# Kernel tuning notes

Hardware: AMD Instinct MI355X
Metric: run time of the kernel (lower is better)

## Reference

```python
"""Hybrid bidirectional encoder block with parallel head groups (Hymba-style).

One layer:
  h  = RMSNorm(x)
  z  = h @ W_in                       -> [q | k | v | u] column partition
  ya = 2-D neighbourhood attention(q, k, v)   (16 heads x 64, QK-norm, 2-D rel-pos bias)
  ys = bidirectional S5 (u)           (64 channel groups x 16, 64-dim complex state per group) + GELU + GLU
  x  = x + concat(RMSNorm(ya), RMSNorm(ys)) @ W_out
  x  = x + SwiGLU(RMSNorm(x))

Inputs: x [BATCH, SEQ, D_MODEL] float32 plus per-layer parameters stacked on a leading DEPTH axis.
Output: [BATCH, SEQ, D_MODEL].
"""
import math
import jax, jax.numpy as jnp
from jax import lax

D_MODEL = 2048
BATCH = 4
SEQ = 4096
DEPTH = 1

GRID_W = 64
WIN_H = 8
WIN_W = 16
ATTN_WIDTH = D_MODEL // 2
SSM_WIDTH = D_MODEL - ATTN_WIDTH
MIX_WIDTH = ATTN_WIDTH + SSM_WIDTH
HEAD_DIM = 64
N_HEADS = ATTN_WIDTH // HEAD_DIM
SSM_GROUP_CH = 16
SSM_GROUPS = SSM_WIDTH // SSM_GROUP_CH
SSM_STATE = 64
N_DIRS = 2
D_FF = ((8 * D_MODEL + 3 * 256 - 1) // (3 * 256)) * 256
IN_WIDTH = 3 * ATTN_WIDTH + SSM_WIDTH
RMS_EPS = 1e-6
NEG_INF = -1e30


def rmsnorm(x, g):
    xf = x.astype(jnp.float32)
    y = xf * lax.rsqrt(jnp.mean(xf * xf, axis=-1, keepdims=True) + RMS_EPS)
    return (y * g.astype(jnp.float32)).astype(x.dtype)


def neighbourhood_attention(q, k, v, q_gain, k_gain, rpb):
    """q,k,v: [B, S, H, Dh]; rpb: [H, 2*WIN_H-1, 2*WIN_W-1]. Returns [B, S, H*Dh]."""
    b, s, h, dh = q.shape
    rows = s // GRID_W
    kh = min(WIN_H, rows)
    q = rmsnorm(q, q_gain)
    k = rmsnorm(k, k_gain)
    qg = q.reshape(b, rows, GRID_W, h, dh)
    kg = k.reshape(b, rows, GRID_W, h, dh)
    vg = v.reshape(b, rows, GRID_W, h, dh)
    r_idx = jnp.arange(rows)
    row_start = jnp.clip(r_idx - kh // 2, 0, rows - kh)
    key_rows = row_start[:, None] + jnp.arange(kh)[None, :]
    k_blk = kg[:, key_rows]
    v_blk = vg[:, key_rows]
    c_idx = jnp.arange(GRID_W)
    col_start = jnp.clip(c_idx - WIN_W // 2, 0, GRID_W - WIN_W)
    col_in = (c_idx[None, :] >= col_start[:, None]) & (c_idx[None, :] < col_start[:, None] + WIN_W)
    dr_idx = key_rows - r_idx[:, None] + (WIN_H - 1)
    dc_idx = jnp.clip(c_idx[None, :] - c_idx[:, None], -(WIN_W - 1), WIN_W - 1) + (WIN_W - 1)
    bias = rpb[:, dr_idx[:, None, :, None], dc_idx[None, :, None, :]].astype(jnp.float32)
    scale = 1.0 / math.sqrt(dh)
    scores = jnp.einsum('brqhd,brikhd->bhrqik', qg, k_blk).astype(jnp.float32) * scale
    scores = jnp.where(col_in[None, None, None, :, None, :], scores + bias[None], NEG_INF)
    p = jax.nn.softmax(scores.reshape(b, h, rows, GRID_W, kh * GRID_W), axis=-1)
    p = p.reshape(b, h, rows, GRID_W, kh, GRID_W).astype(v.dtype)
    out = jnp.einsum('bhrqik,brikhd->brqhd', p, v_blk)
    return out.reshape(b, s, h * dh)


def _linear_recurrence(e1, e2):
    a1, b1 = e1
    a2, b2 = e2
    return a2 * a1, a2 * b1 + b2


def s5_bidirectional(u, a_re, a_im, b_re, b_im, c_re, c_im, log_step, d_skip, w_glu, b_glu):
    """u: [B, S, SSM_WIDTH]. a_*: [2, G, P]; b_*: [2, G, P, C]; c_*: [2, G, C, P];
    log_step: [2, G]; d_skip: [SSM_WIDTH]; w_glu: [SSM_WIDTH, SSM_WIDTH]; b_glu: [SSM_WIDTH]."""
    b, s, _ = u.shape
    ug = u.astype(jnp.float32).reshape(b, s, SSM_GROUPS, SSM_GROUP_CH)
    uc = lax.complex(ug, jnp.zeros_like(ug))
    y = jnp.zeros_like(ug)
    for d in range(N_DIRS):
        lam = lax.complex(jnp.minimum(a_re[d].astype(jnp.float32), -1e-4), a_im[d].astype(jnp.float32))
        dt = jnp.exp(log_step[d].astype(jnp.float32))[:, None]
        lam_bar = jnp.exp(lam * dt)
        b_mat = lax.complex(b_re[d].astype(jnp.float32), b_im[d].astype(jnp.float32))
        b_bar = ((lam_bar - 1.0) / lam)[:, :, None] * b_mat
        c_mat = lax.complex(c_re[d].astype(jnp.float32), c_im[d].astype(jnp.float32))
        bu = jnp.einsum('bsgc,gpc->bsgp', uc, b_bar)
        a_seq = jnp.broadcast_to(lam_bar[None, None], (1, s, SSM_GROUPS, SSM_STATE))
        _, states = lax.associative_scan(_linear_recurrence, (a_seq, bu), reverse=(d == 1), axis=1)
        y = y + jnp.real(jnp.einsum('bsgp,gcp->bsgc', states, c_mat))
    y = y.reshape(b, s, SSM_WIDTH) + d_skip.astype(jnp.float32) * ug.reshape(b, s, SSM_WIDTH)
    y = jax.nn.gelu(y.astype(u.dtype))
    return y * jax.nn.sigmoid(y @ w_glu + b_glu)


def setup_inputs(seed: int = 0) -> dict:
    key = jax.random.key(seed)
    ks = jax.random.split(key, 24)
    f32 = jnp.float32
    L, G, P, C = DEPTH, SSM_GROUPS, SSM_STATE, SSM_GROUP_CH
    nrm = lambda k, shp, sc: jax.random.normal(k, shp, f32) * sc
    a_im_base = jnp.pi * jnp.arange(P, dtype=f32)
    return {
        "x": jax.random.normal(ks[0], (BATCH, SEQ, D_MODEL), f32),
        "g_mix": 1.0 + nrm(ks[1], (L, D_MODEL), 0.05),
        "w_in": nrm(ks[2], (L, D_MODEL, IN_WIDTH), D_MODEL ** -0.5),
        "q_gain": 1.0 + nrm(ks[3], (L, HEAD_DIM), 0.05),
        "k_gain": 1.0 + nrm(ks[4], (L, HEAD_DIM), 0.05),
        "rpb": nrm(ks[5], (L, N_HEADS, 2 * WIN_H - 1, 2 * WIN_W - 1), 0.5),
        "ssm_a_re": -0.5 + nrm(ks[6], (L, N_DIRS, G, P), 0.01),
        "ssm_a_im": a_im_base + nrm(ks[7], (L, N_DIRS, G, P), 0.01),
        "ssm_b_re": nrm(ks[8], (L, N_DIRS, G, P, C), (2 * C) ** -0.5),
        "ssm_b_im": nrm(ks[9], (L, N_DIRS, G, P, C), (2 * C) ** -0.5),
        "ssm_c_re": nrm(ks[10], (L, N_DIRS, G, C, P), (2 * P) ** -0.5),
        "ssm_c_im": nrm(ks[11], (L, N_DIRS, G, C, P), (2 * P) ** -0.5),
        "ssm_log_step": jax.random.uniform(ks[12], (L, N_DIRS, G), f32, math.log(1e-3), math.log(1e-1)),
        "ssm_d": nrm(ks[13], (L, SSM_WIDTH), 1.0),
        "w_glu": nrm(ks[14], (L, SSM_WIDTH, SSM_WIDTH), SSM_WIDTH ** -0.5),
        "b_glu": nrm(ks[15], (L, SSM_WIDTH), 0.02),
        "g_out_attn": 1.0 + nrm(ks[16], (L, ATTN_WIDTH), 0.05),
        "g_out_ssm": 1.0 + nrm(ks[17], (L, SSM_WIDTH), 0.05),
        "w_out": nrm(ks[18], (L, MIX_WIDTH, D_MODEL), MIX_WIDTH ** -0.5),
        "g_ffn": 1.0 + nrm(ks[19], (L, D_MODEL), 0.05),
        "w_ffn_gate": nrm(ks[20], (L, D_MODEL, D_FF), D_MODEL ** -0.5),
        "w_ffn_up": nrm(ks[21], (L, D_MODEL, D_FF), D_MODEL ** -0.5),
        "w_ffn_down": nrm(ks[22], (L, D_FF, D_MODEL), D_FF ** -0.5),
    }


def reference(x, g_mix, w_in, q_gain, k_gain, rpb, ssm_a_re, ssm_a_im, ssm_b_re, ssm_b_im,
              ssm_c_re, ssm_c_im, ssm_log_step, ssm_d, w_glu, b_glu, g_out_attn, g_out_ssm,
              w_out, g_ffn, w_ffn_gate, w_ffn_up, w_ffn_down):
    b, s, _ = x.shape
    for l in range(DEPTH):
        h = rmsnorm(x, g_mix[l])
        z = h @ w_in[l]
        q, k, v, u = jnp.split(z, [ATTN_WIDTH, 2 * ATTN_WIDTH, 3 * ATTN_WIDTH], axis=-1)
        q = q.reshape(b, s, N_HEADS, HEAD_DIM)
        k = k.reshape(b, s, N_HEADS, HEAD_DIM)
        v = v.reshape(b, s, N_HEADS, HEAD_DIM)
        ya = neighbourhood_attention(q, k, v, q_gain[l], k_gain[l], rpb[l])
        ys = s5_bidirectional(u, ssm_a_re[l], ssm_a_im[l], ssm_b_re[l], ssm_b_im[l],
                              ssm_c_re[l], ssm_c_im[l], ssm_log_step[l], ssm_d[l],
                              w_glu[l], b_glu[l])
        y = jnp.concatenate([rmsnorm(ya, g_out_attn[l]), rmsnorm(ys, g_out_ssm[l])], axis=-1)
        x = x + y @ w_out[l]
        h = rmsnorm(x, g_ffn[l])
        x = x + (jax.nn.silu(h @ w_ffn_gate[l]) * (h @ w_ffn_up[l])) @ w_ffn_down[l]
    return x
```

## Files before the change

### kernel.hip

```cpp
#include <hip/hip_runtime.h>
#include <cstdio>
#include <cstdint>

#define DUP_PHASE (-1)
#ifndef MK_N_LAUNCHES
#define MK_N_LAUNCHES 1
#endif

#define GAS __attribute__((address_space(1)))
#define LAS __attribute__((address_space(3)))
typedef unsigned short bf16_t;
typedef short bf16x8 __attribute__((ext_vector_type(8)));
typedef short s16x4 __attribute__((ext_vector_type(4)));
typedef float f32x4 __attribute__((ext_vector_type(4)));
typedef float f32x2 __attribute__((ext_vector_type(2)));
typedef unsigned u32x4 __attribute__((ext_vector_type(4)));
typedef unsigned u32x2 __attribute__((ext_vector_type(2)));
typedef int i32x4 __attribute__((ext_vector_type(4)));

constexpr int BATCH = 4, SEQ = 4096, DM = 2048, M = BATCH * SEQ;
constexpr int AW = 1024, SW = 1024, NH = 16, HD = 64, NQKV = 3 * AW, INW = 4096, DFF = 5632;
constexpr int GRIDW = 64, NROWS = SEQ / GRIDW;
constexpr int SG = 64, SC = 16, SP = 64;
constexpr int CL = 32, NCH = SEQ / CL, RCH = M / CL;
constexpr int KS5 = CL * SC + 256;
constexpr float RMS_EPS = 1e-6f;
constexpr int NPHASE = 7;

constexpr size_t MiB = 1u << 20;
constexpr size_t WS_CTL = 0, CTL_ZERO_BYTES = 65536;
constexpr size_t WS_WIN = 1 * MiB, WS_WGLU = 17 * MiB, WS_WOUT = 19 * MiB, WS_WGU = 27 * MiB, WS_WD = 71 * MiB;
constexpr size_t WS_WST = 93 * MiB, WS_KB = 109 * MiB, WS_WO = 111 * MiB, WS_LAML = 157 * MiB;
constexpr size_t WS_XN = 158 * MiB;
constexpr size_t WS_BIG = 222 * MiB;
constexpr size_t WS_A5 = WS_BIG + 96 * MiB, WS_E = WS_BIG + 144 * MiB;
constexpr size_t WS_YAYS = 398 * MiB, WS_SSQ = 462 * MiB, WS_YG = 464 * MiB, WS_WQ = WS_YG, WS_END = 496 * MiB;
constexpr size_t WS_SSQA16 = WS_SSQ, WS_SSQA = WS_SSQ + 1 * MiB, WS_SSQS4 = WS_SSQA + 65536, WS_SSQX8 = WS_SSQS4 + 4 * 65536, WS_SSQ0 = WS_SSQX8 + 8 * 65536, WS_SB = WS_SSQ0 + 65536, WS_FAX = WS_SB + 65536;
static_assert(2 * DFF * 4 <= 65536 && WS_FAX + 65536 <= WS_YG, "ssq");
constexpr int CW_BAR = 4096;
static_assert((size_t)(CW_BAR + 3456) * 4 <= CTL_ZERO_BYTES, "ctl");

constexpr int RING_BYTES = 131072;
constexpr int MISC_OFF = 143360;
constexpr int LDS_BYTES = 147456;

__device__ __forceinline__ unsigned cvt_pk_bf16(float lo, float hi) { unsigned r; asm volatile("v_cvt_pk_bf16_f32 %0, %1, %2" : "=v"(r) : "v"(lo), "v"(hi)); return r; }
__device__ __forceinline__ float bf_lo(unsigned w) { return __uint_as_float(w << 16); }
__device__ __forceinline__ float bf_hi(unsigned w) { return __uint_as_float(w & 0xffff0000u); }
__device__ __forceinline__ float fast_rcp(float x) { return __builtin_amdgcn_rcpf(x); }
__device__ __forceinline__ float fast_exp2(float x) { return __builtin_amdgcn_exp2f(x); }
__device__ __forceinline__ float sigmoidf_(float x) { return fast_rcp(1.0f + fast_exp2(-1.44269504089f * x)); }
__device__ __forceinline__ float gelu_tanh(float x) { const float t = x * (1.0f + 0.044715f * x * x); return x * fast_rcp(1.0f + fast_exp2(-2.30220818f * t)); }
__device__ __forceinline__ float wave_sum(float v) {
#pragma unroll
    for (int o = 1; o < 64; o <<= 1) v += __shfl_xor(v, o);
    return v;
}

namespace pg8 {
constexpr int BM = 256, BK = 64, HALF = 128, HTB = HALF * BK * 2, NXCD = 8, WGM = 8;
__host__ __device__ __forceinline__ int lds_byte(int r, int c) { const int st = (r >> 4) * 2 + (c >> 5), rr = r & 15, cc = c & 31, ob = rr * 64 + cc * 2; return st * 1024 + (ob ^ (((ob >> 9) & 1) << 5)); }
__host__ __device__ __forceinline__ void stage_rc(int b, int& R, int& C) { const int st = b / 1024, sb = b % 1024, swz = sb ^ (((sb >> 9) & 1) << 5); R = (st >> 1) * 16 + swz / 64; C = (st & 1) * 32 + (swz % 64) / 2; }
__host__ __device__ __forceinline__ int perm32(int rho) { const int n = rho >> 4, i = rho & 15; return 8 * (i >> 2) + 4 * n + (i & 3); }

struct Unit { int pm, pn, g, kh; };
struct Gemm { const bf16_t* A; const bf16_t* Bt; int lda, ldb, K; size_t sA, sB; const bf16_t* Bt2; };

struct StaticOrder {
    int nM, nN, nwg, G, c;
    __device__ void init(int M_, int N_, int G_, int c_) { nM = M_ / BM; nN = N_ / BM; nwg = nM * nN; G = G_; c = c_; }
    __device__ bool next(int i, Unit& u) const {
        const long L = (long)i * G + c; if (L >= nwg) return false;
        int wgid = (int)L; { const int q = nwg / NXCD, r = nwg % NXCD, xcd = wgid % NXCD, off = wgid / NXCD; wgid = (xcd < r ? xcd * (q + 1) : r * (q + 1) + (xcd - r) * q) + off; }
        const int nig = WGM * nN, gid = wgid / nig, fm = gid * WGM, gsz = (nM - fm) < WGM ? (nM - fm) : WGM;
        u.pm = fm + ((wgid % nig) % gsz); u.pn = (wgid % nig) / gsz; u.g = 0; u.kh = 0; return true;
    }
};
struct SplitKOrder {
    StaticOrder so;
    __device__ bool next(int i, Unit& u) const { if (!so.next(i >> 1, u)) return false; u.kh = i & 1; return true; }
};
struct ListOrder {
    int n; Unit u0, u1;
    __device__ bool next(int i, Unit& u) const { if (i >= n) return false; u = i == 0 ? u0 : u1; return true; }
};
struct BatchOrder {
    int nM, nN, nwg, G, c;
    __device__ void init(int nM_, int nN_, int nb, int G_, int c_) { nM = nM_; nN = nN_; nwg = nM * nN * nb; G = G_; c = c_; }
    __device__ bool next(int i, Unit& u) const {
        const long L = (long)i * G + c; if (L >= nwg) return false;
        const int l = (int)L; u.pn = l % nN; u.pm = (l / nN) % nM; u.g = (l / (nN * nM)) % SG; u.kh = 0; return true;
    }
};

__device__ __forceinline__ f32x4 mma16(bf16x8 a, bf16x8 b, f32x4 c) { return __builtin_amdgcn_mfma_f32_16x16x32_bf16(a, b, c, 0, 0, 0); }
__device__ __forceinline__ i32x4 mma16(bf16x8 a, bf16x8 b, i32x4 c) { return __builtin_amdgcn_mfma_i32_16x16x64_i8(__builtin_bit_cast(i32x4, a), __builtin_bit_cast(i32x4, b), c, 0, 0, 0); }
template <class Epi, class Sched>
__device__ __forceinline__ void gemm_phase(LAS unsigned char* lds, const Gemm g, const Sched& S, const Epi& E) {
    int tid = threadIdx.x; asm volatile("" : "+v"(tid));
    const int wid = __builtin_amdgcn_readfirstlane(tid >> 6), lane = tid & 63, wr = wid >> 2, wc = wid & 3, fr = lane & 15, fq = lane >> 4;
    const int K = g.K, nt = K / BK;
    unsigned voffA[2], voffB[2], voffT[2], voffS[2];
#pragma unroll
    for (int i = 0; i < 2; ++i) { int R, C; stage_rc(tid * 16 + i * 8192, R, C); const int Rb = Epi::PERM ? ((R & ~31) + perm32(R & 31)) : R;
        voffA[i] = (unsigned)(R * g.lda + C) * 2u; voffB[i] = (unsigned)(Rb * g.ldb + C) * 2u;
        voffT[i] = (unsigned)((((Rb >> 4) - (C >> 4) + 3) * 256 + (Rb & 15) * 16 + (C & 15)) * 2); voffS[i] = (unsigned)(Rb * 256 + C) * 2u; }
    const size_t kstep = (size_t)(BK * 2);
    const size_t hstepA = (size_t)HALF * g.lda * 2, hstepB = (size_t)HALF * g.ldb * 2;
    const unsigned ldsw = (unsigned)wid * 1024u;
    const int aoff = lds_byte(wr * 64 + fr, fq * 8), boff = lds_byte(wc * 32 + fr, fq * 8);
#define PG8_SA(b, h) (((b) * 2 + (h)) * HTB)
#define PG8_SB(b, h) ((4 + (b) * 2 + (h)) * HTB)
#define PG8_STAGE(bufoff, gbase, voff) do { _Pragma("unroll") for (int _i = 0; _i < 2; ++_i) \
        __builtin_amdgcn_global_load_lds((const unsigned*)((const char*)(gbase) + (voff)[_i]), (LAS unsigned*)(lds + (bufoff) + ldsw + _i * 8192), 16, 0, 0); } while (0)
#define PG8_LDA(dst, b, h) do { _Pragma("unroll") for (int m = 0; m < 4; ++m) _Pragma("unroll") for (int k = 0; k < 2; ++k) dst[m][k] = *(const LAS bf16x8*)(lds + PG8_SA(b, h) + aoff + m * 2048 + k * 1024); } while (0)
#define PG8_LDB(dst, b, h) do { _Pragma("unroll") for (int n = 0; n < 2; ++n) _Pragma("unroll") for (int k = 0; k < 2; ++k) dst[n][k] = *(const LAS bf16x8*)(lds + PG8_SB(b, h) + boff + n * 2048 + k * 1024); } while (0)
#define PG8_MMA(ai, bj, At, Bt) do { __builtin_amdgcn_s_setprio(1); _Pragma("unroll") for (int m = 0; m < 4; ++m) _Pragma("unroll") for (int n = 0; n < 2; ++n) _Pragma("unroll") for (int k = 0; k < 2; ++k) \
        acc[ai][bj][m][n] = mma16(Bt[n][k], At[m][k], acc[ai][bj][m][n]); __builtin_amdgcn_s_setprio(0); } while (0)
#define PG8_WAIT_V(n) asm volatile("s_waitcnt vmcnt(" #n ")" ::: "memory")
#define PG8_WAIT_L(n) asm volatile("s_waitcnt lgkmcnt(" #n ")" ::: "memory")
#define PG8_BAR __builtin_amdgcn_s_barrier()
#define PG8_SCHED __builtin_amdgcn_sched_barrier(0)
    Unit cur, nxt; int ui = 0;
    if (!S.next(0, cur)) return;
    typename Epi::acc_t acc[2][2][4][2];
#pragma unroll
    for (int a = 0; a < 2; ++a)
#pragma unroll
        for (int b = 0; b < 2; ++b)
// ... 442 lines not shown
#pragma unroll
            for (int ks = 0; ks < 2; ++ks) { float gr[8], gi[8];
#pragma unroll
                for (int j = 0; j < 8; ++j) { const int p = 32 * ks + 8 * g4 + j; const f32x2 cm = Cm[(d * 64 + p) * 16 + c16], lp = LP[(d * 64 + p) * 33 + tau];
                    gr[j] = cm.x * lp.x - cm.y * lp.y; gi[j] = -(cm.x * lp.y + cm.y * lp.x); }
                u32x4 wr_, wi_; wr_.x = cvt_pk_bf16(gr[0], gr[1]); wr_.y = cvt_pk_bf16(gr[2], gr[3]); wr_.z = cvt_pk_bf16(gr[4], gr[5]); wr_.w = cvt_pk_bf16(gr[6], gr[7]);
                wi_.x = cvt_pk_bf16(gi[0], gi[1]); wi_.y = cvt_pk_bf16(gi[2], gi[3]); wi_.z = cvt_pk_bf16(gi[4], gi[5]); wi_.w = cvt_pk_bf16(gi[6], gi[7]);
                acc = __builtin_amdgcn_mfma_f32_16x16x32_bf16(__builtin_bit_cast(bf16x8, wr_), Bf[ks], acc, 0, 0, 0);
                acc = __builtin_amdgcn_mfma_f32_16x16x32_bf16(__builtin_bit_cast(bf16x8, wi_), Bf[2 + ks], acc, 0, 0, 0); }
#pragma unroll
            for (int e = 0; e < 4; ++e) Kt[((d * 32 + tau) * 16 + 4 * g4 + e) * 16 + c16] = acc[e]; } } }
    __syncthreads();
    { const int d = q >> 1, ri = q & 1, p = tid >> 3, s0 = (tid & 7) * 4;
      bf16_t* dst = (bf16_t*)(ws + WS_WST) + ((size_t)g * 256 + q * 64 + p) * 512 + s0 * 16;
      float bx_[16], by_[16];
#pragma unroll
      for (int e = 0; e < 16; ++e) { bx_[e] = Bb[(d * 64 + p) * 32 + e]; by_[e] = Bb[(d * 64 + p) * 32 + 16 + e]; }
#pragma unroll
      for (int sp = 0; sp < 4; ++sp) { const int pw = d == 0 ? (CL - 1 - (s0 + sp)) : (s0 + sp); const f32x2 lp = LP[(d * 64 + p) * 33 + pw]; float v[16];
#pragma unroll
          for (int e = 0; e < 16; ++e) v[e] = ri == 0 ? (lp.x * bx_[e] - lp.y * by_[e]) : (lp.x * by_[e] + lp.y * bx_[e]);
          u32x4 w0, w1; w0.x = cvt_pk_bf16(v[0], v[1]); w0.y = cvt_pk_bf16(v[2], v[3]); w0.z = cvt_pk_bf16(v[4], v[5]); w0.w = cvt_pk_bf16(v[6], v[7]);
          w1.x = cvt_pk_bf16(v[8], v[9]); w1.y = cvt_pk_bf16(v[10], v[11]); w1.z = cvt_pk_bf16(v[12], v[13]); w1.w = cvt_pk_bf16(v[14], v[15]);
          *(u32x4*)(dst + sp * 16) = w0; *(u32x4*)(dst + sp * 16 + 8) = w1; } }
    { const int L = 16 * q + (tid >> 5), c = (tid >> 1) & 15, c0 = (tid & 1) * 8;
      if (L < 63) { const float dsv = dsk[g * SC + c]; float v[8];
          const LAS float* k0 = Kt + ((L >= 31 ? (L - 31) : (32 + 31 - L)) * 16 + c) * 16 + c0;
#pragma unroll
          for (int e = 0; e < 8; ++e) v[e] = k0[e];
          if (L == 31) { const LAS float* k1 = Kt + (32 * 16 + c) * 16 + c0;
#pragma unroll
              for (int e = 0; e < 8; ++e) v[e] += k1[e] + ((c == c0 + e) ? dsv : 0.f); }
          u32x4 w; w.x = cvt_pk_bf16(v[0], v[1]); w.y = cvt_pk_bf16(v[2], v[3]); w.z = cvt_pk_bf16(v[4], v[5]); w.w = cvt_pk_bf16(v[6], v[7]);
          *(u32x4*)((bf16_t*)(ws + WS_KB) + (((size_t)g * 64 + L) * 16 + c) * 16 + c0) = w; } }
    { const int c = tid & 15, s = 8 * q + ((tid >> 4) & 7), hi2 = tid >> 7;
      bf16_t* dst = (bf16_t*)(ws + WS_WO) + ((size_t)g * 512 + s * 16 + c) * 256;
      { const int d = hi2 >> 1, ri = hi2 & 1, pw = d == 0 ? (s + 1) : (CL - s);
#pragma unroll 1
        for (int pb = 0; pb < 8; ++pb) { float v[8];
#pragma unroll
            for (int e = 0; e < 8; ++e) { const int p = 8 * pb + e; const f32x2 cm = Cm[(d * 64 + p) * 16 + c], lp = LP[(d * 64 + p) * 33 + pw];
                v[e] = ri == 0 ? (cm.x * lp.x - cm.y * lp.y) : -(cm.x * lp.y + cm.y * lp.x); }
            u32x4 w; w.x = cvt_pk_bf16(v[0], v[1]); w.y = cvt_pk_bf16(v[2], v[3]); w.z = cvt_pk_bf16(v[4], v[5]); w.w = cvt_pk_bf16(v[6], v[7]);
            *(u32x4*)(dst + hi2 * 64 + 8 * pb) = w; } } }
    __syncthreads();
}

__device__ __forceinline__ void p0_prologue(const Args& a, LAS unsigned char* lds, int vcu, int G, int tid) {
    asm volatile("" : "+v"(tid));
    const int wave = __builtin_amdgcn_readfirstlane(tid >> 6), lane = tid & 63;
    unsigned char* ws = a.ws;
    S5Params P5; p0_s5_params(a, (vcu < SG * 4 ? vcu : SG * 4 - 1) >> 2, tid, P5);
    const int gw = vcu * 8 + wave, NGW = G * 8;
    constexpr int I_IN = (DM / 64) * (INW / 64), I_GL = (SW / 64) * (SW / 64), I_OUT = (DM / 64) * (DM / 64), I_GU = (DM / 64) * (DFF / 64), I_DN = (DFF / 64) * (DM / 64);
    constexpr int NITEMS = I_IN + I_GL + I_OUT + 2 * I_GU + I_DN;
    const float* x = a.in[I_X]; bf16_t* XN = (bf16_t*)(ws + WS_XN); float* ssq0 = (float*)(ws + WS_SSQ0);
    const int n_tr = (NITEMS + NGW - 1) / NGW, n_xn = (M + 2 * NGW - 1) / (2 * NGW), n_steps = n_tr + n_xn, tstep = vcu % n_steps;
    for (int st = 0; st < n_steps; ++st) {
        if (st == tstep) { for (int it = vcu; it < SG * 4; it += G) { if (it != vcu) p0_s5_params(a, it >> 2, tid, P5); p0_s5_tables(a, lds, it >> 2, it & 3, tid, P5); } }
        if (st < n_tr) {
            int r = gw + st * NGW; if (r >= NITEMS) continue;
            if (r < I_IN) { const int nb = INW / 64, kb = r / nb, n0 = (r % nb) * 64; p0_transpose_item(a.in[I_WIN], INW, a.in[I_GMIX], (bf16_t*)(ws + WS_WIN), DM, n0, kb * 64, n0, lane); continue; } r -= I_IN;
            if (r < I_GL) { const int nb = SW / 64, kb = r / nb, n0 = (r % nb) * 64; p0_transpose_item(a.in[I_WGLU], SW, nullptr, (bf16_t*)(ws + WS_WGLU), SW, n0, kb * 64, n0, lane); continue; } r -= I_GL;
            if (r < I_OUT) { const int nb = DM / 64, kb = r / nb, n0 = (r % nb) * 64, k0 = kb * 64;
                p0_transpose_item(a.in[I_WOUT], DM, k0 < AW ? a.in[I_GOA] : a.in[I_GOS] - AW, (bf16_t*)(ws + WS_WOUT), DM, n0, k0, n0, lane); continue; } r -= I_OUT;
            if (r < 2 * I_GU) { const int up = r >= I_GU; if (up) r -= I_GU; const int nb = DFF / 64, kb = r / nb, n0 = (r % nb) * 64;
                p0_transpose_item(up ? a.in[I_WU] : a.in[I_WG], DFF, a.in[I_GFFN], (bf16_t*)(ws + WS_WGU), DM, 256 * (n0 >> 7) + (n0 & 127) + (up ? 128 : 0), kb * 64, n0, lane); continue; } r -= 2 * I_GU;
            { const int nb = DM / 64, kb = r / nb, n0 = (r % nb) * 64; p0_transpose_item(a.in[I_WD], DM, nullptr, (bf16_t*)(ws + WS_WD), DFF, n0, kb * 64, n0, lane); }
            continue; }
        { const int m = gw + (st - n_tr) * 2 * NGW; if (m >= M) continue; const int m1 = m + NGW < M ? m + NGW : m;
        const f32x4* xr0 = (const f32x4*)(x + (size_t)m * DM) + lane; const f32x4* xr1 = (const f32x4*)(x + (size_t)m1 * DM) + lane; f32x4 v0[8], v1[8]; float s0 = 0.f, s1 = 0.f;
#pragma unroll
        for (int j = 0; j < 8; ++j) { v0[j] = __builtin_nontemporal_load(xr0 + 64 * j); v1[j] = __builtin_nontemporal_load(xr1 + 64 * j); }
        u32x2* o0 = (u32x2*)(XN + (size_t)m * DM) + lane; u32x2* o1 = (u32x2*)(XN + (size_t)m1 * DM) + lane;
#pragma unroll
        for (int j = 0; j < 8; ++j) { s0 += (v0[j][0] * v0[j][0] + v0[j][1] * v0[j][1]) + (v0[j][2] * v0[j][2] + v0[j][3] * v0[j][3]); s1 += (v1[j][0] * v1[j][0] + v1[j][1] * v1[j][1]) + (v1[j][2] * v1[j][2] + v1[j][3] * v1[j][3]);
            u32x2 w; w.x = cvt_pk_bf16(v0[j][0], v0[j][1]); w.y = cvt_pk_bf16(v0[j][2], v0[j][3]); o0[64 * j] = w;
            u32x2 w2; w2.x = cvt_pk_bf16(v1[j][0], v1[j][1]); w2.y = cvt_pk_bf16(v1[j][2], v1[j][3]); o1[64 * j] = w2; }
        s0 = wave_sum(s0); s1 = wave_sum(s1);
        if (lane == 0) { ssq0[m] = s0; ssq0[m1] = s1; } }
    }
}

constexpr int ATT_PF = 6;
constexpr int KROW = 144, AROW = 160;
constexpr int AHEAD = 64 * AROW;
constexpr int ABUF = 2 * AHEAD;
constexpr int ABUF2 = 2 * ABUF;
constexpr int ATT_RPB_OFF = 2 * ABUF2;
static_assert(ATT_RPB_OFF + 16 * 465 * 4 <= MISC_OFF, "attention LDS");

__device__ __forceinline__ void attn_phase(const Args& a, LAS unsigned char* lds, volatile LAS unsigned* MISC, int vcu, int G, int has_g2, int tid) {
    asm volatile("" : "+v"(tid));
    const int wave = __builtin_amdgcn_readfirstlane(tid >> 6), lane = tid & 63, ql = lane & 15, g4 = lane >> 4;
    const bf16_t* QKV = (const bf16_t*)(a.ws + WS_BIG); bf16_t* YAYS = (bf16_t*)(a.ws + WS_YAYS); float* ssqa16 = (float*)(a.ws + WS_SSQA16);
    LAS float* rpbL = (LAS float*)(lds + ATT_RPB_OFF);
    for (int i = tid; i < 16 * 465; i += 512) rpbL[i] = a.in[I_RPB][i] * 1.44269504089f;
    const int j = wave & 3, hsel = wave >> 2;
    const int cq = 16 * j + ql, cs = min(max(cq - 8, 0), GRIDW - 16), wb = (j == 0) ? 0 : (j == 1) ? 8 : (j == 2) ? 24 : 32;
    int it_lo, it_hi, it_step;
    if (G == 256) { const int x_ = vcu >> 5, k_ = vcu & 15; it_step = 16; if (has_g2) { it_lo = x_ * 256 + 208 + k_; it_hi = x_ * 256 + 256; } else { it_lo = x_ * 256 + k_; it_hi = x_ * 256 + 208; } }
    else { it_lo = vcu; it_hi = BATCH * NROWS * 8; it_step = G; }
#define ATT_FETCH(dst) do { if (tid == 0) { const int nx_ = ((dst) == 20) ? it_lo : item + it_step; MISC[dst] = (unsigned)(nx_ < it_hi ? nx_ : -1); } } while (0)
    int item = 0;
    ATT_FETCH(20);
    __syncthreads();
    item = __builtin_amdgcn_readfirstlane((int)MISC[20]);
    const int skey = tid >> 3, sch = tid & 7;
    const unsigned ldstK = (unsigned)(skey * KROW + sch * 16), ldstV = (unsigned)(skey * AROW + sch * 16);
    u32x4 R[4][4];
#define ATT_UN(it_) ((((it_) >> 8) << 5) | ((it_) & 31))
#define ATT_HP(it_) (((it_) >> 5) & 7)
#define ATT_BASE(it_) (QKV + ((size_t)(ATT_UN(it_) >> 6) * SEQ + 64 * min(max((ATT_UN(it_) & 63) - 4, 0), NROWS - 8) + skey) * NQKV + AW + 128 * ATT_HP(it_) + 8 * sch)
#define ATT_SRC2(base_, s_, rr_, i_) ((base_) + (size_t)((((s_) & 3) * 2) + (rr_)) * 64 * NQKV + ((s_) < 4 ? 0 : AW) + 64 * (i_))
#define ATT_LOAD(slot_, base_, s_) do { _Pragma("unroll") for (int rr_ = 0; rr_ < 2; ++rr_) _Pragma("unroll") for (int i_ = 0; i_ < 2; ++i_) R[slot_][rr_ * 2 + i_] = *(const u32x4*)ATT_SRC2(base_, s_, rr_, i_); } while (0)
    if (item >= 0) { const bf16_t* kb0 = ATT_BASE(item);
#pragma unroll
        for (int p = 0; p < 3; ++p) ATT_LOAD(p, kb0, p);
    }
    while (item >= 0) {
        const int un_ = ATT_UN(item), b = un_ >> 6, r = un_ & 63, hp = ATT_HP(item), h = 2 * hp + hsel, row_start = min(max(r - 4, 0), NROWS - 8);
        ATT_FETCH(21);
        const size_t tq = (size_t)b * SEQ + 64 * r + cq;
        bf16x8 Qf[2];
        { const u32x4* qp = (const u32x4*)(QKV + tq * NQKV + 64 * h + 8 * g4); Qf[0] = __builtin_bit_cast(bf16x8, qp[0]); Qf[1] = __builtin_bit_cast(bf16x8, qp[4]); }
        const LAS float* bl = rpbL + h * 465 + (row_start - r + 7) * 31 + (wb + 4 * g4 - cq + 15);
        f32x4 S[8][2]; bf16x8 Pf[8]; f32x4 O[4]; float sum = 0.f; int nitem = -1;
        const bf16_t* kcur = ATT_BASE(item); const bf16_t* knxt = kcur;
#pragma unroll
        for (int dt = 0; dt < 4; ++dt) O[dt] = (f32x4){0.f, 0.f, 0.f, 0.f};
#pragma unroll
        for (int st = 0; st < 8; ++st) {
            LAS unsigned char* buf = lds + (st & 1) * ABUF2;
            { const unsigned ld_ = st < 4 ? ldstK : ldstV;
#pragma unroll
              for (int rr = 0; rr < 2; ++rr) { *(LAS u32x4*)(buf + rr * ABUF + ld_) = R[st & 3][rr * 2]; *(LAS u32x4*)(buf + rr * ABUF + AHEAD + ld_) = R[st & 3][rr * 2 + 1]; } }
            if (st + 3 < 8) ATT_LOAD((st + 3) & 3, kcur, st + 3); else ATT_LOAD((st + 3) & 3, knxt, st + 3 - 8);
            asm volatile("s_waitcnt lgkmcnt(0)" ::: "memory"); __builtin_amdgcn_s_barrier(); asm volatile("" ::: "memory");
            if (st == 0) { nitem = __builtin_amdgcn_readfirstlane((int)MISC[21]); const int ni_ = nitem >= 0 ? nitem : item; knxt = ATT_BASE(ni_); }
#pragma unroll
            for (int rr = 0; rr < 2; ++rr) {
                const LAS unsigned char* hb = buf + rr * ABUF + hsel * AHEAD;
                if (st < 4) {
                    const int kr = 2 * st + rr;
#pragma unroll
                    for (int t = 0; t < 2; ++t) {
                        const LAS unsigned char* kp = hb + (wb + 16 * t + ql) * KROW + g4 * 16;
                        const bf16x8 k0 = *(const LAS bf16x8*)kp, k1 = *(const LAS bf16x8*)(kp + 64);
                        f32x4 acc = (f32x4){0.f, 0.f, 0.f, 0.f};
                        acc = __builtin_amdgcn_mfma_f32_16x16x32_bf16(k0, Qf[0], acc, 0, 0, 0);
                        acc = __builtin_amdgcn_mfma_f32_16x16x32_bf16(k1, Qf[1], acc, 0, 0, 0);
#pragma unroll
                        for (int e = 0; e < 4; ++e) { const int ck = wb + 16 * t + 4 * g4 + e;
                            const float bias = bl[kr * 31 + 16 * t + e];
                            acc[e] = (ck >= cs && ck < cs + 16) ? acc[e] + bias : -1e30f; }
                        S[kr][t] = acc; }
                } else {
                    const int kr = 2 * (st - 4) + rr;
                    const LAS unsigned char* rp = hb + (wb + 4 * g4 + ((lane & 15) >> 2)) * AROW + (lane & 3) * 8;
#pragma unroll
                    for (int dt = 0; dt < 4; ++dt) {
                        const s16x4 lo = __builtin_amdgcn_ds_read_tr16_b64_v4i16((LAS s16x4*)(rp + dt * 32));
                        const s16x4 hi = __builtin_amdgcn_ds_read_tr16_b64_v4i16((LAS s16x4*)(rp + 16 * AROW + dt * 32));
                        const bf16x8 av = (bf16x8){lo[0], lo[1], lo[2], lo[3], hi[0], hi[1], hi[2], hi[3]};
                        O[dt] = __builtin_amdgcn_mfma_f32_16x16x32_bf16(av, Pf[kr], O[dt], 0, 0, 0); }
                }
            }
            if (st == 3) {
#pragma unroll
                for (int k2 = 0; k2 < 8; ++k2) { f32x4 p0, p1;
#pragma unroll
                    for (int e = 0; e < 4; ++e) { p0[e] = fast_exp2(S[k2][0][e]); p1[e] = fast_exp2(S[k2][1][e]); sum += p0[e] + p1[e]; }
                    Pf[k2] = __builtin_bit_cast(bf16x8, pg8::pack8(p0, p1)); }
                sum += __shfl_xor(sum, 16); sum += __shfl_xor(sum, 32);
            }
        }
        const float inv = fast_rcp(sum); float ssq_acc = 0.f;
        bf16_t* op = YAYS + tq * DM + 64 * h + 4 * g4;
#pragma unroll
        for (int dt = 0; dt < 4; ++dt) { const f32x4 o = O[dt] * inv; ssq_acc += (o[0] * o[0] + o[1] * o[1]) + (o[2] * o[2] + o[3] * o[3]);
            u32x2 w; w.x = cvt_pk_bf16(o[0], o[1]); w.y = cvt_pk_bf16(o[2], o[3]); *(u32x2*)(op + 16 * dt) = w; }
        ssq_acc += __shfl_xor(ssq_acc, 16); ssq_acc += __shfl_xor(ssq_acc, 32);
        if (g4 == 0) ssqa16[tq * 16 + h] = ssq_acc;
        item = nitem;
    }
#undef ATT_FETCH
#undef ATT_BASE
#undef ATT_SRC2
#undef ATT_LOAD
#undef ATT_UN
#undef ATT_HP
}

__device__ __forceinline__ void scan_chain(const Args& a, int g, int pm, int tid) {
    asm volatile("" : "+v"(tid));
    if (tid >= 256) return;
    const float* E = (const float*)(a.ws + WS_E); bf16_t* A5 = (bf16_t*)(a.ws + WS_A5); const f32x2* LAML = (const f32x2*)(a.ws + WS_LAML);
    const int p = tid & 63, d = (tid >> 6) & 1, b = 2 * pm + (tid >> 7);
    const f32x2 lam = LAML[(g * 2 + d) * SP + p];
    float xr = 0.f, xi = 0.f;
    const size_t R0 = (size_t)g * RCH + b * NCH;
#pragma unroll 1
    for (int rd = 0; rd < NCH / 32; ++rd) { float er[32], ei[32];
#pragma unroll
        for (int j = 0; j < 32; ++j) { const int kk = rd * 32 + j, k = d == 0 ? kk : NCH - 1 - kk; const float* ep = E + (R0 + k) * 256 + d * 128 + p; er[j] = ep[0]; ei[j] = ep[64]; }
#pragma unroll
        for (int j = 0; j < 32; ++j) { const int kk = rd * 32 + j, k = d == 0 ? kk : NCH - 1 - kk;
            bf16_t* ap = A5 + (R0 + k) * KS5 + 512 + d * 128 + p; ap[0] = (bf16_t)(cvt_pk_bf16(xr, 0.f) & 0xffffu); ap[64] = (bf16_t)(cvt_pk_bf16(xi, 0.f) & 0xffffu);
            const float nr = lam.x * xr - lam.y * xi + er[j], ni = lam.x * xi + lam.y * xr + ei[j]; xr = nr; xi = ni; } }
}

__device__ __forceinline__ unsigned pack_i8x4(float a, float b, float c, float d) {
    const int ia = (int)__builtin_rintf(a), ib = (int)__builtin_rintf(b), ic = (int)__builtin_rintf(c), id = (int)__builtin_rintf(d);
    return (unsigned)(ia & 255) | ((unsigned)(ib & 255) << 8) | ((unsigned)(ic & 255) << 16) | ((unsigned)id << 24);
}
struct QRow { u32x4 w[4]; };
__device__ __forceinline__ void quant_row_load(QRow& r, const bf16_t* src, int lane) {
    const u32x4* sp = (const u32x4*)(src + 32 * lane);
#pragma unroll
    for (int j = 0; j < 4; ++j) r.w[j] = sp[j];
}
__device__ __forceinline__ float quant_row_finish(const QRow& r, unsigned char* dst, int lane) {
    float mx = 0.f;
#pragma unroll
    for (int j = 0; j < 4; ++j) { const u32x4 w = r.w[j];
        mx = fmaxf(fmaxf(fmaxf(mx, fmaxf(fabsf(bf_lo(w.x)), fabsf(bf_hi(w.x)))), fmaxf(fabsf(bf_lo(w.y)), fabsf(bf_hi(w.y)))), fmaxf(fmaxf(fabsf(bf_lo(w.z)), fabsf(bf_hi(w.z))), fmaxf(fabsf(bf_lo(w.w)), fabsf(bf_hi(w.w))))); }
#pragma unroll
    for (int o = 1; o < 64; o <<= 1) mx = fmaxf(mx, __shfl_xor(mx, o));
    mx = fmaxf(mx, 1e-20f);
    const float inv = 127.0f / mx;
    unsigned q[8];
#pragma unroll
    for (int j = 0; j < 4; ++j) { const u32x4 w = r.w[j];
        q[2 * j] = pack_i8x4(bf_lo(w.x) * inv, bf_hi(w.x) * inv, bf_lo(w.y) * inv, bf_hi(w.y) * inv); q[2 * j + 1] = pack_i8x4(bf_lo(w.z) * inv, bf_hi(w.z) * inv, bf_lo(w.w) * inv, bf_hi(w.w) * inv); }
    u32x4* dp = (u32x4*)(dst + 32 * lane); dp[0] = (u32x4){q[0], q[1], q[2], q[3]}; dp[1] = (u32x4){q[4], q[5], q[6], q[7]};
    return mx * (1.0f / 127.0f);
}

__global__ void __launch_bounds__(512, 2) hymba_fwd(Args args) {
    extern __shared__ __attribute__((aligned(16))) unsigned char lds_raw[];
    LAS unsigned char* lds = (LAS unsigned char*)lds_raw;
    volatile LAS unsigned* MISC = (volatile LAS unsigned*)(lds + MISC_OFF);
    const int tid = threadIdx.x;
    const int G = gridDim.x; const int bx = blockIdx.x; const int vcu = (G % 8 == 0) ? (bx % 8) * (G / 8) + bx / 8 : bx;
    unsigned char* ws = args.ws;
    unsigned* ctl = (unsigned*)(ws + WS_CTL);
    for (int u = tid; u < (LDS_BYTES - MISC_OFF) / 4; u += 512) MISC[u] = 0u;
    __syncthreads();
    XcdBarrier bar; bar.bar = ctl + CW_BAR; bar.x = 0; bar.st = nullptr;
    if (MK_N_LAUNCHES == 1) bar = xcd_barrier_post(ctl + CW_BAR, MISC + 8);
    const int lo = args.ph_lo, hi = args.ph_hi;
#define IN(k) (lo <= (k) && (k) < hi)
#define SEAM(k) do { if (IN(k) && IN((k) + 1)) xcd_barrier(bar); } while (0)
    bf16_t* WIN = (bf16_t*)(ws + WS_WIN); bf16_t* WGLU = (bf16_t*)(ws + WS_WGLU); bf16_t* WOUT = (bf16_t*)(ws + WS_WOUT); bf16_t* WGU = (bf16_t*)(ws + WS_WGU); bf16_t* WD = (bf16_t*)(ws + WS_WD);
    bf16_t* WST = (bf16_t*)(ws + WS_WST); bf16_t* KBT = (bf16_t*)(ws + WS_KB); bf16_t* WOT = (bf16_t*)(ws + WS_WO);
    bf16_t* XN = (bf16_t*)(ws + WS_XN); bf16_t* YG = (bf16_t*)(ws + WS_YG); bf16_t* XB = (bf16_t*)(ws + WS_XN);
    bf16_t* QKV = (bf16_t*)(ws + WS_BIG); bf16_t* A5 = (bf16_t*)(ws + WS_A5); float* E = (float*)(ws + WS_E); bf16_t* HB = (bf16_t*)(ws + WS_BIG);
    bf16_t* YAYS = (bf16_t*)(ws + WS_YAYS);
    float* ssqa16 = (float*)(ws + WS_SSQA16); float* ssqa = (float*)(ws + WS_SSQA); float* ssqs4 = (float*)(ws + WS_SSQS4); float* ssqx8 = (float*)(ws + WS_SSQX8);
    LAS float* XL = (LAS float*)(lds + RING_BYTES);

#define REP(k) _Pragma("unroll") for (int rep_ = (DUP_PHASE == (k)) ? 0 : 1; rep_ < 2; ++rep_)
#define ALPHA ((rep_ == 0 && args.dup >= 0) ? 0.0f : 1.0f)
    if (IN(0)) { REP(0) { p0_prologue(args, lds, vcu, G, tid); __syncthreads(); } SEAM(0); }
    if (IN(1)) {
        pg8::Gemm g{XN, WIN, DM, DM, DM, 0, 0, nullptr}; pg8::StaticOrder S; S.init(M, INW, G, bx);
        pg8::EpiZ Ep{QKV, A5, args.in[I_QG], args.in[I_KG], XL, (const float*)(ws + WS_SSQ0)};
        REP(1) pg8::gemm_phase(lds, g, S, Ep);
        SEAM(1);
    }
    if (IN(2)) {
// ... 86 lines not shown
```

Measured before the change: 1.214 ms.

## Process two query rows per attention item sharing a nine-row K/V window

Restructures the neighbourhood-attention loop so each work item handles two adjacent query rows. Their 8-row key windows overlap, so K/V are staged once over a 9-row span and reused by both rows. This halves the item count and the per-item K/V global loads and LDS staging. Softmax changes from a stored-score two-pass scheme to per-stage exp and PV accumulation with a precomputed column mask. The MISC-based item fetch and barrier are replaced by computing the next item directly. The cost is higher register pressure (two Q and O sets) and an extra stage with partial activity at the window edges.

```diff
diff --git a/kernel.hip b/kernel.hip
--- a/kernel.hip
+++ b/kernel.hip
@@ -45,6 +45,8 @@
 constexpr int LDS_BYTES = 147456;
 
 __device__ __forceinline__ unsigned cvt_pk_bf16(float lo, float hi) { unsigned r; asm volatile("v_cvt_pk_bf16_f32 %0, %1, %2" : "=v"(r) : "v"(lo), "v"(hi)); return r; }
+__device__ __forceinline__ unsigned cvt_pk_bf16_t(float lo, float hi) { unsigned r; asm volatile("s_nop 0\n\tv_cvt_pk_bf16_f32 %0, %1, %2" : "=v"(r) : "v"(lo), "v"(hi)); return r; }
+__device__ __forceinline__ unsigned cvt_pk_bf16_tm(float lo, float hi) { unsigned r; asm volatile("s_nop 0\n\tv_cvt_pk_bf16_f32 %0, %1, %2\n\ts_nop 1" : "=v"(r) : "v"(lo), "v"(hi)); return r; }
 __device__ __forceinline__ float bf_lo(unsigned w) { return __uint_as_float(w << 16); }
 __device__ __forceinline__ float bf_hi(unsigned w) { return __uint_as_float(w & 0xffff0000u); }
 __device__ __forceinline__ float fast_rcp(float x) { return __builtin_amdgcn_rcpf(x); }
@@ -653,13 +655,14 @@
     }
 }
 
-constexpr int ATT_PF = 6;
+constexpr int ATT_NS = 9;
+constexpr int ATT_CHAIN_ITEMS = 0;
 constexpr int KROW = 144, AROW = 160;
 constexpr int AHEAD = 64 * AROW;
 constexpr int ABUF = 2 * AHEAD;
 constexpr int ABUF2 = 2 * ABUF;
 constexpr int ATT_RPB_OFF = 2 * ABUF2;
-static_assert(ATT_RPB_OFF + 16 * 465 * 4 <= MISC_OFF, "attention LDS");
+static_assert(ATT_RPB_OFF + (16 * 465 + 16) * 4 <= MISC_OFF, "attention LDS");
 
 __device__ __forceinline__ void attn_phase(const Args& a, LAS unsigned char* lds, volatile LAS unsigned* MISC, int vcu, int G, int has_g2, int tid) {
     asm volatile("" : "+v"(tid));
@@ -670,94 +673,96 @@
     const int j = wave & 3, hsel = wave >> 2;
     const int cq = 16 * j + ql, cs = min(max(cq - 8, 0), GRIDW - 16), wb = (j == 0) ? 0 : (j == 1) ? 8 : (j == 2) ? 24 : 32;
     int it_lo, it_hi, it_step;
-    if (G == 256) { const int x_ = vcu >> 5, k_ = vcu & 15; it_step = 16; if (has_g2) { it_lo = x_ * 256 + 208 + k_; it_hi = x_ * 256 + 256; } else { it_lo = x_ * 256 + k_; it_hi = x_ * 256 + 208; } }
-    else { it_lo = vcu; it_hi = BATCH * NROWS * 8; it_step = G; }
-#define ATT_FETCH(dst) do { if (tid == 0) { const int nx_ = ((dst) == 20) ? it_lo : item + it_step; MISC[dst] = (unsigned)(nx_ < it_hi ? nx_ : -1); } } while (0)
-    int item = 0;
-    ATT_FETCH(20);
-    __syncthreads();
-    item = __builtin_amdgcn_readfirstlane((int)MISC[20]);
+    if (G == 256) { const int x_ = vcu >> 5, k_ = vcu & 15; it_step = 16;
+        if (has_g2) { it_lo = x_ * 128 + 128 - 16 * ATT_CHAIN_ITEMS + k_; it_hi = x_ * 128 + 128; } else { it_lo = x_ * 128 + k_; it_hi = x_ * 128 + 128 - 16 * ATT_CHAIN_ITEMS; } }
+    else { it_lo = vcu; it_hi = BATCH * (NROWS / 2) * 8; it_step = G; }
+    int item = it_lo < it_hi ? it_lo : -1;
     const int skey = tid >> 3, sch = tid & 7;
     const unsigned ldstK = (unsigned)(skey * KROW + sch * 16), ldstV = (unsigned)(skey * AROW + sch * 16);
-    u32x4 R[4][4];
-#define ATT_UN(it_) ((((it_) >> 8) << 5) | ((it_) & 31))
-#define ATT_HP(it_) (((it_) >> 5) & 7)
-#define ATT_BASE(it_) (QKV + ((size_t)(ATT_UN(it_) >> 6) * SEQ + 64 * min(max((ATT_UN(it_) & 63) - 4, 0), NROWS - 8) + skey) * NQKV + AW + 128 * ATT_HP(it_) + 8 * sch)
-#define ATT_SRC2(base_, s_, rr_, i_) ((base_) + (size_t)((((s_) & 3) * 2) + (rr_)) * 64 * NQKV + ((s_) < 4 ? 0 : AW) + 64 * (i_))
-#define ATT_LOAD(slot_, base_, s_) do { _Pragma("unroll") for (int rr_ = 0; rr_ < 2; ++rr_) _Pragma("unroll") for (int i_ = 0; i_ < 2; ++i_) R[slot_][rr_ * 2 + i_] = *(const u32x4*)ATT_SRC2(base_, s_, rr_, i_); } while (0)
-    if (item >= 0) { const bf16_t* kb0 = ATT_BASE(item);
-#pragma unroll
-        for (int p = 0; p < 3; ++p) ATT_LOAD(p, kb0, p);
-    }
+    u32x4 R[3][4];
+#define ATT_UN(it_) ((((it_) >> 7) << 5) | (((it_) & 15) << 1))
+#define ATT_HP(it_) (((it_) >> 4) & 7)
+#define ATT_RS0(it_) min(max((ATT_UN(it_) & 63) - 4, 0), NROWS - 8)
+#define ATT_BASE(it_) (QKV + ((size_t)(ATT_UN(it_) >> 6) * SEQ + 64 * ATT_RS0(it_) + skey) * NQKV + AW + 128 * ATT_HP(it_) + 8 * sch)
+#define ATT_LOAD(slot_, base_, rs0_, s_) do { const bf16_t* p_ = (base_) + (size_t)min((s_), NROWS - 1 - (rs0_)) * (64 * NQKV); \
+        R[slot_][0] = *(const u32x4*)p_; R[slot_][1] = *(const u32x4*)(p_ + 64); R[slot_][2] = *(const u32x4*)(p_ + AW); R[slot_][3] = *(const u32x4*)(p_ + AW + 64); } while (0)
+    if (item >= 0) { const bf16_t* kb0 = ATT_BASE(item); const int rs_ = ATT_RS0(item);
+#pragma unroll
+        for (int p = 0; p < 3; ++p) ATT_LOAD(p, kb0, rs_, p);
+    }
+    f32x4 mka[2];
+#pragma unroll
+    for (int t = 0; t < 2; ++t)
+#pragma unroll
+        for (int e = 0; e < 4; ++e) { const int ck = wb + 16 * t + 4 * g4 + e; mka[t][e] = (ck >= cs && ck < cs + 16) ? 0.f : -1e30f; }
+    if (tid < 16) { rpbL[-16 + tid] = 0.f; rpbL[16 * 465 + tid] = 0.f; }
+    int par = 0;
     while (item >= 0) {
-        const int un_ = ATT_UN(item), b = un_ >> 6, r = un_ & 63, hp = ATT_HP(item), h = 2 * hp + hsel, row_start = min(max(r - 4, 0), NROWS - 8);
-        ATT_FETCH(21);
-        const size_t tq = (size_t)b * SEQ + 64 * r + cq;
-        bf16x8 Qf[2];
-        { const u32x4* qp = (const u32x4*)(QKV + tq * NQKV + 64 * h + 8 * g4); Qf[0] = __builtin_bit_cast(bf16x8, qp[0]); Qf[1] = __builtin_bit_cast(bf16x8, qp[4]); }
-        const LAS float* bl = rpbL + h * 465 + (row_start - r + 7) * 31 + (wb + 4 * g4 - cq + 15);
-        f32x4 S[8][2]; bf16x8 Pf[8]; f32x4 O[4]; float sum = 0.f; int nitem = -1;
-        const bf16_t* kcur = ATT_BASE(item); const bf16_t* knxt = kcur;
-#pragma unroll
-        for (int dt = 0; dt < 4; ++dt) O[dt] = (f32x4){0.f, 0.f, 0.f, 0.f};
-#pragma unroll
-        for (int st = 0; st < 8; ++st) {
-            LAS unsigned char* buf = lds + (st & 1) * ABUF2;
-            { const unsigned ld_ = st < 4 ? ldstK : ldstV;
-#pragma unroll
-              for (int rr = 0; rr < 2; ++rr) { *(LAS u32x4*)(buf + rr * ABUF + ld_) = R[st & 3][rr * 2]; *(LAS u32x4*)(buf + rr * ABUF + AHEAD + ld_) = R[st & 3][rr * 2 + 1]; } }
-            if (st + 3 < 8) ATT_LOAD((st + 3) & 3, kcur, st + 3); else ATT_LOAD((st + 3) & 3, knxt, st + 3 - 8);
+        const int un_ = ATT_UN(item), b = un_ >> 6, r0 = un_ & 63, hp = ATT_HP(item), h = 2 * hp + hsel;
+        const int rs0 = min(max(r0 - 4, 0), NROWS - 8), rs1 = min(max(r0 - 3, 0), NROWS - 8), dd = rs1 - rs0;
+        const int nitem = item + it_step < it_hi ? item + it_step : -1, ni_ = nitem >= 0 ? nitem : item;
+        const bf16_t* kcur = ATT_BASE(item); const bf16_t* knxt = ATT_BASE(ni_); const int rs0n = ATT_RS0(ni_);
+        const size_t tq0 = (size_t)b * SEQ + 64 * r0 + cq;
+        bf16x8 Qf[2][2];
+#pragma unroll
+        for (int q = 0; q < 2; ++q) { const u32x4* qp = (const u32x4*)(QKV + (tq0 + 64 * q) * NQKV + 64 * h + 8 * g4); Qf[q][0] = __builtin_bit_cast(bf16x8, qp[0]); Qf[q][1] = __builtin_bit_cast(bf16x8, qp[4]); }
+        const LAS float* bl0 = rpbL + h * 465 + (rs0 - r0 + 7) * 31 + (wb + 4 * g4 - cq + 15); const LAS float* bl1 = bl0 - 31;
+        f32x4 O[2][4]; float sum[2] = {0.f, 0.f};
+#pragma unroll
+        for (int q = 0; q < 2; ++q)
+#pragma unroll
+            for (int dt = 0; dt < 4; ++dt) O[q][dt] = (f32x4){0.f, 0.f, 0.f, 0.f};
+#pragma unroll
+        for (int st = 0; st < ATT_NS; ++st) {
+            LAS unsigned char* buf = lds + ((st ^ par) & 1) * ABUF2;
+            *(LAS u32x4*)(buf + ldstK) = R[st % 3][0]; *(LAS u32x4*)(buf + AHEAD + ldstK) = R[st % 3][1];
+            *(LAS u32x4*)(buf + ABUF + ldstV) = R[st % 3][2]; *(LAS u32x4*)(buf + ABUF + AHEAD + ldstV) = R[st % 3][3];
+            if (st + 3 < ATT_NS) ATT_LOAD(st % 3, kcur, rs0, st + 3); else ATT_LOAD(st % 3, knxt, rs0n, st + 3 - ATT_NS);
             asm volatile("s_waitcnt lgkmcnt(0)" ::: "memory"); __builtin_amdgcn_s_barrier(); asm volatile("" ::: "memory");
-            if (st == 0) { nitem = __builtin_amdgcn_readfirstlane((int)MISC[21]); const int ni_ = nitem >= 0 ? nitem : item; knxt = ATT_BASE(ni_); }
-#pragma unroll
-            for (int rr = 0; rr < 2; ++rr) {
-                const LAS unsigned char* hb = buf + rr * ABUF + hsel * AHEAD;
-                if (st < 4) {
-                    const int kr = 2 * st + rr;
-#pragma unroll
-                    for (int t = 0; t < 2; ++t) {
-                        const LAS unsigned char* kp = hb + (wb + 16 * t + ql) * KROW + g4 * 16;
-                        const bf16x8 k0 = *(const LAS bf16x8*)kp, k1 = *(const LAS bf16x8*)(kp + 64);
-                        f32x4 acc = (f32x4){0.f, 0.f, 0.f, 0.f};
-                        acc = __builtin_amdgcn_mfma_f32_16x16x32_bf16(k0, Qf[0], acc, 0, 0, 0);
-                        acc = __builtin_amdgcn_mfma_f32_16x16x32_bf16(k1, Qf[1], acc, 0, 0, 0);
-#pragma unroll
-                        for (int e = 0; e < 4; ++e) { const int ck = wb + 16 * t + 4 * g4 + e;
-                            const float bias = bl[kr * 31 + 16 * t + e];
-                            acc[e] = (ck >= cs && ck < cs + 16) ? acc[e] + bias : -1e30f; }
-                        S[kr][t] = acc; }
-                } else {
-                    const int kr = 2 * (st - 4) + rr;
-                    const LAS unsigned char* rp = hb + (wb + 4 * g4 + ((lane & 15) >> 2)) * AROW + (lane & 3) * 8;
-#pragma unroll
-                    for (int dt = 0; dt < 4; ++dt) {
-                        const s16x4 lo = __builtin_amdgcn_ds_read_tr16_b64_v4i16((LAS s16x4*)(rp + dt * 32));
-                        const s16x4 hi = __builtin_amdgcn_ds_read_tr16_b64_v4i16((LAS s16x4*)(rp + 16 * AROW + dt * 32));
-                        const bf16x8 av = (bf16x8){lo[0], lo[1], lo[2], lo[3], hi[0], hi[1], hi[2], hi[3]};
-                        O[dt] = __builtin_amdgcn_mfma_f32_16x16x32_bf16(av, Pf[kr], O[dt], 0, 0, 0); }
+            const bool act0 = st < 8, act1 = (st == 0) ? (dd == 0) : (st == 8) ? (dd == 1) : true;
+            if (act0 || act1) {
+                bf16x8 kf[2][2], av[4];
+                { const LAS unsigned char* hb = buf + hsel * AHEAD;
+#pragma unroll
+                  for (int t = 0; t < 2; ++t) { const LAS unsigned char* kp = hb + (wb + 16 * t + ql) * KROW + g4 * 16; kf[t][0] = *(const LAS bf16x8*)kp; kf[t][1] = *(const LAS bf16x8*)(kp + 64); }
+                  const LAS unsigned char* rp = hb + ABUF + (wb + 4 * g4 + ((lane & 15) >> 2)) * AROW + (lane & 3) * 8;
+#pragma unroll
+                  for (int dt = 0; dt < 4; ++dt) {
+                      const s16x4 lo = __builtin_amdgcn_ds_read_tr16_b64_v4i16((LAS s16x4*)(rp + dt * 32));
+                      const s16x4 hi = __builtin_amdgcn_ds_read_tr16_b64_v4i16((LAS s16x4*)(rp + 16 * AROW + dt * 32));
+                      av[dt] = (bf16x8){lo[0], lo[1], lo[2], lo[3], hi[0], hi[1], hi[2], hi[3]}; } }
+#pragma unroll
+                for (int q = 0; q < 2; ++q) {
+                    if (q == 0 ? !act0 : !act1) continue;
+                    const LAS float* bl = (q == 0 ? bl0 : bl1) + st * 31;
+                    f32x4 pv[2];
+#pragma unroll
+                    for (int t = 0; t < 2; ++t) { f32x4 acc = (f32x4){0.f, 0.f, 0.f, 0.f};
+                        acc = __builtin_amdgcn_mfma_f32_16x16x32_bf16(kf[t][0], Qf[q][0], acc, 0, 0, 0);
+                        acc = __builtin_amdgcn_mfma_f32_16x16x32_bf16(kf[t][1], Qf[q][1], acc, 0, 0, 0);
+#pragma unroll
+                        for (int e = 0; e < 4; ++e) { const float p = fast_exp2((acc[e] + bl[16 * t + e]) + mka[t][e]); pv[t][e] = p; sum[q] += p; } }
+                    u32x4 pw; pw.x = cvt_pk_bf16_t(pv[0][0], pv[0][1]); pw.y = cvt_pk_bf16_t(pv[0][2], pv[0][3]); pw.z = cvt_pk_bf16_t(pv[1][0], pv[1][1]); pw.w = cvt_pk_bf16_tm(pv[1][2], pv[1][3]);
+                    const bf16x8 Pf = __builtin_bit_cast(bf16x8, pw);
+#pragma unroll
+                    for (int dt = 0; dt < 4; ++dt) O[q][dt] = __builtin_amdgcn_mfma_f32_16x16x32_bf16(av[dt], Pf, O[q][dt], 0, 0, 0);
                 }
             }
-            if (st == 3) {
-#pragma unroll
-                for (int k2 = 0; k2 < 8; ++k2) { f32x4 p0, p1;
-#pragma unroll
-                    for (int e = 0; e < 4; ++e) { p0[e] = fast_exp2(S[k2][0][e]); p1[e] = fast_exp2(S[k2][1][e]); sum += p0[e] + p1[e]; }
-                    Pf[k2] = __builtin_bit_cast(bf16x8, pg8::pack8(p0, p1)); }
-                sum += __shfl_xor(sum, 16); sum += __shfl_xor(sum, 32);
-            }
         }
-        const float inv = fast_rcp(sum); float ssq_acc = 0.f;
-        bf16_t* op = YAYS + tq * DM + 64 * h + 4 * g4;
-#pragma unroll
-        for (int dt = 0; dt < 4; ++dt) { const f32x4 o = O[dt] * inv; ssq_acc += (o[0] * o[0] + o[1] * o[1]) + (o[2] * o[2] + o[3] * o[3]);
-            u32x2 w; w.x = cvt_pk_bf16(o[0], o[1]); w.y = cvt_pk_bf16(o[2], o[3]); *(u32x2*)(op + 16 * dt) = w; }
-        ssq_acc += __shfl_xor(ssq_acc, 16); ssq_acc += __shfl_xor(ssq_acc, 32);
-        if (g4 == 0) ssqa16[tq * 16 + h] = ssq_acc;
+        par ^= (ATT_NS & 1);
+#pragma unroll
+        for (int q = 0; q < 2; ++q) { float sm = sum[q]; sm += __shfl_xor(sm, 16); sm += __shfl_xor(sm, 32);
+            const float inv = fast_rcp(sm); float ssq_acc = 0.f; const size_t tq = tq0 + 64 * q;
+            bf16_t* op = YAYS + tq * DM + 64 * h + 4 * g4;
+#pragma unroll
+            for (int dt = 0; dt < 4; ++dt) { const f32x4 o = O[q][dt] * inv; ssq_acc += (o[0] * o[0] + o[1] * o[1]) + (o[2] * o[2] + o[3] * o[3]);
+                u32x2 w; w.x = cvt_pk_bf16(o[0], o[1]); w.y = cvt_pk_bf16(o[2], o[3]); *(u32x2*)(op + 16 * dt) = w; }
+            ssq_acc += __shfl_xor(ssq_acc, 16); ssq_acc += __shfl_xor(ssq_acc, 32);
+            if (g4 == 0) ssqa16[tq * 16 + h] = ssq_acc; }
         item = nitem;
     }
-#undef ATT_FETCH
 #undef ATT_BASE
-#undef ATT_SRC2
+#undef ATT_RS0
 #undef ATT_LOAD
 #undef ATT_UN
 #undef ATT_HP
```

After: 1.210 ms. No clear change (-0.3%).
